# Kernel tuning notes

Measured on AMD Instinct MI355X. Metric: run time of the kernel, lower is better.

## Reference

```python
import jax
import jax.numpy as jnp
from jax import lax

D_MODEL = 1024
BATCH = 16
SEQ = 256
DEPTH = 4
DEC_BATCH = 8
DEC_SEQ = 4096
PAST_LEN = 256

GRID_W = 64
EPS = 1e-6
ROPE_BASE = 10000.0
BLOCK = 128
NEG_INF = -1e30
D_RNN = 1024
RNN_BLOCKS = 8
RNN_BW = D_RNN // RNN_BLOCKS
CONV_W = 4
CONV_LEFT = (CONV_W - 1) // 2
LRU_C = 8.0
MLA_HEADS = 8
MLA_NOPE = 64
MLA_ROPE = 32
MLA_V = 64
Q_LORA = 384
KV_LORA = 256
MLA_WIDTH = MLA_HEADS * MLA_V
SWA_HEADS = 8
SWA_KV_HEADS = 2
SWA_GROUPS = SWA_HEADS // SWA_KV_HEADS
SWA_HD = 64
WINDOW = 128
SWA_WIDTH = SWA_HEADS * SWA_HD
N_BRANCH = 3
D_IN = (2 * D_RNN + Q_LORA + KV_LORA + MLA_ROPE + MLA_WIDTH
        + SWA_HEADS * SWA_HD + 2 * SWA_KV_HEADS * SWA_HD + SWA_WIDTH + N_BRANCH * D_MODEL)


def _in_split_points():
    sizes = (D_RNN, D_RNN, Q_LORA, KV_LORA, MLA_ROPE, MLA_WIDTH, SWA_HEADS * SWA_HD,
             SWA_KV_HEADS * SWA_HD, SWA_KV_HEADS * SWA_HD, SWA_WIDTH, N_BRANCH * D_MODEL)
    pts, acc = [], 0
    for s in sizes[:-1]:
        acc += s
        pts.append(acc)
    return pts


def rmsnorm(x, g):
    xf = x.astype(jnp.float32)
    y = xf * lax.rsqrt(jnp.mean(xf * xf, axis=-1, keepdims=True) + EPS)
    return (y * g.astype(jnp.float32)).astype(x.dtype)


def axial_rope_tables(n_tok, rot_dim):
    rows = n_tok // GRID_W
    row = jnp.repeat(jnp.arange(rows, dtype=jnp.float32), GRID_W)
    col = jnp.tile(jnp.arange(GRID_W, dtype=jnp.float32), rows)
    half = rot_dim // 2
    freqs = ROPE_BASE ** (-jnp.arange(0, half, 2, dtype=jnp.float32) / half)
    ang_r = row[:, None] * freqs[None, :]
    ang_c = col[:, None] * freqs[None, :]
    ang = jnp.concatenate([ang_r, ang_r, ang_c, ang_c], axis=-1)
    return jnp.cos(ang), jnp.sin(ang)


def apply_rope(x, cos, sin):
    r = x.shape[-1]
    q = r // 4
    rot = jnp.concatenate([-x[..., q:2 * q], x[..., :q], -x[..., 3 * q:], x[..., 2 * q:3 * q]], axis=-1)
    shape = (1, x.shape[1]) + (1,) * (x.ndim - 3) + (r,)
    return x * cos.reshape(shape).astype(x.dtype) + rot * sin.reshape(shape).astype(x.dtype)


def centred_conv(x, w, b):
    L = x.shape[1]
    xp = jnp.pad(x, ((0, 0), (CONV_LEFT, CONV_W - 1 - CONV_LEFT), (0, 0)))
    acc = xp[:, 0:L] * w[0]
    for k in range(1, CONV_W):
        acc = acc + xp[:, k:k + L] * w[k]
    return acc + b


def rglru_scan(x, h0, w_a, b_a, w_i, b_i, lam, reverse):
    B, L, _ = x.shape
    xb = x.reshape(B, L, RNN_BLOCKS, RNN_BW)
    r = jax.nn.sigmoid((jnp.einsum("blnc,ncd->blnd", xb, w_a).reshape(B, L, D_RNN) + b_a).astype(jnp.float32))
    i = jax.nn.sigmoid((jnp.einsum("blnc,ncd->blnd", xb, w_i).reshape(B, L, D_RNN) + b_i).astype(jnp.float32))
    log_a = LRU_C * r * jax.nn.log_sigmoid(lam.astype(jnp.float32))
    a = jnp.exp(log_a)
    u = jnp.sqrt(-jnp.expm1(2.0 * log_a)) * i * x.astype(jnp.float32)

    def combine(e1, e2):
        return (e1[0] * e2[0], e2[0] * e1[1] + e2[1])

    a_cum, h = lax.associative_scan(combine, (a, u), reverse=reverse, axis=1)
    return (h + a_cum * h0.astype(jnp.float32)[:, None, :]).astype(x.dtype)


def rglru_branch(x_rnn, h0_f, h0_b, p):
    xc = centred_conv(x_rnn, p["conv_w"], p["conv_b"])
    h_f = rglru_scan(xc, h0_f, p["lru_wa"][0], p["lru_ba"][0], p["lru_wi"][0], p["lru_bi"][0], p["lru_lam"][0], False)
    h_b = rglru_scan(xc, h0_b, p["lru_wa"][1], p["lru_ba"][1], p["lru_wi"][1], p["lru_bi"][1], p["lru_lam"][1], True)
    return h_f, h_b


def mla_q(c_q, p):
    B, L = c_q.shape[:2]
    q = (rmsnorm(c_q, p["mla_q_norm"]) @ p["mla_w_uq"]).reshape(B, L, MLA_HEADS, MLA_NOPE + MLA_ROPE)
    return q[..., :MLA_NOPE], q[..., MLA_NOPE:]


def mla_kv_up(ckv, p):
    B, L = ckv.shape[:2]
    kv = (ckv @ p["mla_w_ukv"]).reshape(B, L, MLA_HEADS, MLA_NOPE + MLA_V)
    return kv[..., :MLA_NOPE], kv[..., MLA_NOPE:]


def mla_attend(q_nope, q_rope, k_nope, k_rope, v):
    B, Lq = q_nope.shape[:2]
    nb = Lq // BLOCK
    scale = (MLA_NOPE + MLA_ROPE) ** -0.5
    qn = q_nope.reshape(B, nb, BLOCK, MLA_HEADS, MLA_NOPE).swapaxes(0, 1)
    qr = q_rope.reshape(B, nb, BLOCK, MLA_HEADS, MLA_ROPE).swapaxes(0, 1)

    def block(args):
        qn_b, qr_b = args
        s = jnp.einsum("bqhd,bkhd->bhqk", qn_b, k_nope) + jnp.einsum("bqhr,bkr->bhqk", qr_b, k_rope)
        pr = jax.nn.softmax(s.astype(jnp.float32) * scale, axis=-1).astype(v.dtype)
        return jnp.einsum("bhqk,bkhd->bqhd", pr, v)

    o = lax.map(block, (qn, qr))
    return o.swapaxes(0, 1).reshape(B, Lq, MLA_WIDTH)


def sink_softmax(s, sink):
    sk = jnp.broadcast_to(sink.astype(jnp.float32).reshape(1, SWA_KV_HEADS, SWA_GROUPS, 1, 1), s.shape[:-1] + (1,))
    return jax.nn.softmax(jnp.concatenate([s, sk], axis=-1), axis=-1)[..., :-1]


def swa_context(q, k, v, sink):
    B, L = q.shape[:2]
    nb = L // BLOCK
    scale = SWA_HD ** -0.5
    qb = q.reshape(B, nb, BLOCK, SWA_KV_HEADS, SWA_GROUPS, SWA_HD).swapaxes(0, 1)

    def block(q_b):
        s = jnp.einsum("bqhgd,bkhd->bhgqk", q_b, k).astype(jnp.float32) * scale
        pr = sink_softmax(s, sink).astype(v.dtype)
        return jnp.einsum("bhgqk,bkhd->bqhgd", pr, v)

    o = lax.map(block, qb)
    return o.swapaxes(0, 1).reshape(B, L, SWA_WIDTH)


def swa_latent(q, k, v, k_ctx, v_ctx, sink):
    B, N = q.shape[:2]
    Lc = k_ctx.shape[1]
    nb = N // BLOCK
    scale = SWA_HD ** -0.5
    pad = ((0, 0), (BLOCK, BLOCK), (0, 0), (0, 0))
    kp = jnp.pad(k, pad)
    vp = jnp.pad(v, pad)
    qb = q.reshape(B, nb, BLOCK, SWA_KV_HEADS, SWA_GROUPS, SWA_HD).swapaxes(0, 1)
    offs = jnp.arange(3 * BLOCK)
    band = jnp.abs(jnp.arange(BLOCK)[:, None] + BLOCK - offs[None, :]) <= WINDOW
    ctx_ok = jnp.ones((BLOCK, Lc), dtype=bool)

    def block(args):
        n, q_b = args
        start = n * BLOCK
        k_b = lax.dynamic_slice_in_dim(kp, start, 3 * BLOCK, axis=1)
        v_b = lax.dynamic_slice_in_dim(vp, start, 3 * BLOCK, axis=1)
        kpos = start - BLOCK + offs
        valid = jnp.concatenate([band & ((kpos >= 0) & (kpos < N))[None, :], ctx_ok], axis=1)
        k_all = jnp.concatenate([k_b, k_ctx], axis=1)
        v_all = jnp.concatenate([v_b, v_ctx], axis=1)
        s = jnp.einsum("bqhgd,bkhd->bhgqk", q_b, k_all).astype(jnp.float32) * scale
        s = jnp.where(valid, s, NEG_INF)
        pr = sink_softmax(s, sink).astype(v.dtype)
        return jnp.einsum("bhgqk,bkhd->bqhgd", pr, v_all)

    o = lax.map(block, (jnp.arange(nb), qb))
    return o.swapaxes(0, 1).reshape(B, N, SWA_WIDTH)


def mix_inputs(x, cond, p):
    mod = jax.nn.silu(cond) @ p["w_mod"] + p["b_mod"]
    shift, scale, gate = jnp.split(mod, 3, axis=-1)
    h = rmsnorm(x, p["g_norm"]) * (1 + scale[:, None, :]) + shift[:, None, :]
    parts = jnp.split(h @ p["w_in"], _in_split_points(), axis=-1)
    return gate, parts


def merge_branches(y_rnn, y_mla, y_swa, g_rnn, g_mla, g_swa, merge_logits, p):
    B, L, _ = y_rnn.shape
    m = jax.nn.sigmoid(merge_logits.astype(jnp.float32)).astype(y_rnn.dtype).reshape(B, L, N_BRANCH, D_MODEL)
    u = (m[:, :, 0] * ((y_rnn * jax.nn.silu(g_rnn)) @ p["w_br_rnn"])
         + m[:, :, 1] * ((y_mla * jax.nn.silu(g_mla)) @ p["w_br_mla"])
         + m[:, :, 2] * ((y_swa * jax.nn.silu(g_swa)) @ p["w_br_swa"]))
    return u @ p["w_out"]


def context_layer(x, cond, p):
    B, L, _ = x.shape
    gate, (x_rnn, g_rnn, c_q, c_kv, k_rope, g_mla, q_s, k_s, v_s, g_swa, merge_logits) = mix_inputs(x, cond, p)
    zeros = jnp.zeros((B, D_RNN), x.dtype)
    h_f, h_b = rglru_branch(x_rnn, zeros, zeros, p)
    y_rnn = h_f + h_b
    ckv = rmsnorm(c_kv, p["mla_kv_norm"])
    q_nope, q_rope = mla_q(c_q, p)
    k_nope, v_m = mla_kv_up(ckv, p)
    y_mla = mla_attend(q_nope, q_rope, k_nope, k_rope, v_m)
    q = q_s.reshape(B, L, SWA_KV_HEADS, SWA_GROUPS, SWA_HD)
    k = k_s.reshape(B, L, SWA_KV_HEADS, SWA_HD)
    v = v_s.reshape(B, L, SWA_KV_HEADS, SWA_HD)
    y_swa = swa_context(q, k, v, p["swa_sink"])
    out = merge_branches(y_rnn, y_mla, y_swa, g_rnn, g_mla, g_swa, merge_logits, p)
    x = x + gate[:, None, :] * out
    h_state = jnp.stack([h_f[:, -1], h_b[:, 0]], axis=1)
    return x, ckv, k_rope, k, v, h_state


def latent_layer(x, cond, ckv_ctx, krope_ctx, k_ctx, v_ctx, h_ctx, cos_m, sin_m, cos_s, sin_s, p):
    B, N, _ = x.shape
    gate, (x_rnn, g_rnn, c_q, c_kv, k_rope, g_mla, q_s, k_s, v_s, g_swa, merge_logits) = mix_inputs(x, cond, p)
    h_f, h_b = rglru_branch(x_rnn, h_ctx[:, 0], h_ctx[:, 1], p)
    y_rnn = h_f + h_b
    ckv = rmsnorm(c_kv, p["mla_kv_norm"])
    q_nope, q_rope = mla_q(c_q, p)
    q_rope = apply_rope(q_rope, cos_m, sin_m)
    k_rope_l = apply_rope(k_rope, cos_m, sin_m)
    k_nope_l, v_l = mla_kv_up(ckv, p)
    k_nope_c, v_c = mla_kv_up(ckv_ctx, p)
    y_mla = mla_attend(q_nope, q_rope,
                       jnp.concatenate([k_nope_c, k_nope_l], axis=1),
                       jnp.concatenate([krope_ctx, k_rope_l], axis=1),
                       jnp.concatenate([v_c, v_l], axis=1))
    q = apply_rope(q_s.reshape(B, N, SWA_KV_HEADS, SWA_GROUPS, SWA_HD), cos_s, sin_s)
    k = apply_rope(k_s.reshape(B, N, SWA_KV_HEADS, SWA_HD), cos_s, sin_s)
    v = v_s.reshape(B, N, SWA_KV_HEADS, SWA_HD)
    y_swa = swa_latent(q, k, v, k_ctx, v_ctx, p["swa_sink"])
    out = merge_branches(y_rnn, y_mla, y_swa, g_rnn, g_mla, g_swa, merge_logits, p)
    return x + gate[:, None, :] * out


def setup_inputs(seed: int = 0) -> dict:
    key = jax.random.key(seed)
    ks = iter(jax.random.split(key, 40))

    def nrm(shape, scale=1.0):
# ... rest of the reference not shown
```

## Files before the change

kernel.hip:

```cpp
#include <hip/hip_runtime.h>
#include <hip/hip_cooperative_groups.h>
#include <cstdio>
#include <cstdint>
namespace cg = cooperative_groups;

#ifndef PROBE
#define PROBE 0
#endif
#ifndef MEGA
#define MEGA 1
#endif

typedef unsigned short u16;
using bf16x8 = __attribute__((ext_vector_type(8))) short;
using f32x4 = __attribute__((ext_vector_type(4))) float;
using f32x16 = __attribute__((ext_vector_type(16))) float;
typedef __bf16 bf2_t __attribute__((ext_vector_type(2)));
typedef float f2_t __attribute__((ext_vector_type(2)));
#define DI __device__ __forceinline__

__device__ const float TAB_M[1024] = {
  1.00000000e+00f, 0.00000000e+00f, 1.00000000e+00f, 0.00000000e+00f, 1.00000000e+00f, 0.00000000e+00f, 1.00000000e+00f, 0.00000000e+00f,
  1.00000000e+00f, 0.00000000e+00f, 1.00000000e+00f, 0.00000000e+00f, 1.00000000e+00f, 0.00000000e+00f, 1.00000000e+00f, 0.00000000e+00f,
  5.40302277e-01f, 8.41470957e-01f, 9.50415254e-01f, 3.10983598e-01f, 9.95004177e-01f, 9.98334214e-02f, 9.99500036e-01f, 3.16175036e-02f,
// ... 281 lines not shown
  9.28664625e-01f, 3.70920479e-01f, 9.77255106e-01f, 2.12067112e-01f, 9.92788672e-01f, 1.19877554e-01f, 9.97717679e-01f, 6.75232038e-02f,
  9.99278069e-01f, 3.79908569e-02f, 9.99771714e-01f, 2.13673431e-02f, 9.99927819e-01f, 1.20163653e-02f, 9.99977171e-01f, 6.75741071e-03f,
  2.66642928e-01f, 9.63795364e-01f, -9.98210371e-01f, 5.98003156e-02f, 9.72865343e-01f, -2.31372014e-01f, 7.94808388e-01f, 6.06860459e-01f,
  -7.25932240e-01f, -6.87766254e-01f, -5.82933903e-01f, 8.12519610e-01f, 3.31136853e-01f, 9.43582714e-01f, 7.68994927e-01f, 6.39254928e-01f,
  9.24909055e-01f, 3.80188406e-01f, 9.76047099e-01f, 2.17559248e-01f, 9.92404640e-01f, 1.23016424e-01f, 9.97596025e-01f, 6.92973137e-02f,
  9.99239624e-01f, 3.89901139e-02f, 9.99759495e-01f, 2.19295528e-02f, 9.99923944e-01f, 1.23325698e-02f, 9.99975979e-01f, 6.93523418e-03f,
  -6.66938066e-01f, 7.45113134e-01f, -8.76379430e-01f, -4.81621295e-01f, 9.96578991e-01f, 8.26458037e-02f, 6.74925625e-01f, 7.37885714e-01f,
  -6.53643608e-01f, -7.56802499e-01f, -6.27679706e-01f, 7.78471708e-01f, 3.01137596e-01f, 9.53580678e-01f, 7.57506192e-01f, 6.52827978e-01f,
  9.21060979e-01f, 3.89418334e-01f, 9.74808276e-01f, 2.23044485e-01f, 9.92010653e-01f, 1.26154065e-01f, 9.97471273e-01f, 7.10712075e-02f,
  9.99200106e-01f, 3.99893373e-02f, 9.99747038e-01f, 2.24917568e-02f, 9.99920011e-01f, 1.26487734e-02f, 9.99974728e-01f, 7.11305765e-03f,
  -9.87339258e-01f, -1.58622667e-01f, -4.84639406e-01f, -8.74714017e-01f, 9.21462357e-01f, 3.88467699e-01f, 5.33756077e-01f, 8.45638454e-01f,
  -5.74824035e-01f, -8.18277061e-01f, -6.70441091e-01f, 7.41962790e-01f, 2.70837069e-01f, 9.62625206e-01f, 7.45777905e-01f, 6.66194677e-01f,
  9.17120814e-01f, 3.98609310e-01f, 9.73538578e-01f, 2.28522688e-01f, 9.91606772e-01f, 1.29290432e-01f, 9.97343302e-01f, 7.28448778e-02f,
  9.99159634e-01f, 4.09885161e-02f, 9.99734223e-01f, 2.30539497e-02f, 9.99915957e-01f, 1.29649751e-02f, 9.99973416e-01f, 7.29088066e-03f,
  -3.99985313e-01f, -9.16521549e-01f, 5.63609414e-02f, -9.98410463e-01f, 7.54965365e-01f, 6.55764699e-01f, 3.75752151e-01f, 9.26720202e-01f,
  -4.90260571e-01f, -8.71575892e-01f, -7.11082935e-01f, 7.03108132e-01f, 2.40265876e-01f, 9.70707119e-01f, 7.33813822e-01f, 6.79350674e-01f,
  9.13088918e-01f, 4.07760441e-01f, 9.72238123e-01f, 2.33993664e-01f, 9.91192937e-01f, 1.32425532e-01f, 9.97212172e-01f, 7.46183172e-02f,
  9.99118149e-01f, 4.19876575e-02f, 9.99721110e-01f, 2.36161388e-02f, 9.99911785e-01f, 1.32811759e-02f, 9.99972105e-01f, 7.46870413e-03f,
  5.55113316e-01f, -8.31774771e-01f, 5.80003142e-01f, -8.14614236e-01f, 5.13598442e-01f, 8.58030677e-01f, 2.05897167e-01f, 9.78573620e-01f,
  -4.00799006e-01f, -9.16166008e-01f, -7.49476731e-01f, 6.62030637e-01f, 2.09454417e-01f, 9.77818429e-01f, 7.21617639e-01f, 6.92291796e-01f,
  9.08965766e-01f, 4.16870773e-01f, 9.70906913e-01f, 2.39457220e-01f, 9.90769207e-01f, 1.35559291e-01f, 9.97077882e-01f, 7.63915181e-02f,
  9.99075651e-01f, 4.29867506e-02f, 9.99707639e-01f, 2.41783205e-02f, 9.99907553e-01f, 1.35973748e-02f, 9.99970794e-01f, 7.64652714e-03f,
  9.99843299e-01f, 1.77019257e-02f, 9.25014675e-01f, -3.79931390e-01f, 2.21298173e-01f, 9.75206196e-01f, 2.95478199e-02f, 9.99563396e-01f,
  -3.07332784e-01f, -9.51602101e-01f, -7.85501122e-01f, 6.18860185e-01f, 1.78433523e-01f, 9.83951986e-01f, 7.09193349e-01f, 7.05014050e-01f,
  9.04751658e-01f, 4.25939471e-01f, 9.69545007e-01f, 2.44913206e-01f, 9.90335584e-01f, 1.38691694e-01f, 9.96940494e-01f, 7.81644881e-02f,
  9.99032140e-01f, 4.39858064e-02f, 9.99693930e-01f, 2.47404929e-02f, 9.99903202e-01f, 1.39135728e-02f, 9.99969363e-01f, 7.82434922e-03f,
  5.25321960e-01f, 8.50903511e-01f, 9.85138178e-01f, 1.71763569e-01f, -9.29481089e-02f, 9.95670974e-01f, -1.47732988e-01f, 9.89027262e-01f,
  -2.10795805e-01f, -9.77530122e-01f, -8.19042206e-01f, 5.73733270e-01f, 1.47234216e-01f, 9.89101648e-01f, 6.96544766e-01f, 7.17513323e-01f,
  9.00447130e-01f, 4.34965521e-01f, 9.68152404e-01f, 2.50361472e-01f, 9.89892066e-01f, 1.41822711e-01f, 9.96799886e-01f, 7.99371973e-02f,
  9.98987675e-01f, 4.49848175e-02f, 9.99679863e-01f, 2.53026579e-02f, 9.99898732e-01f, 1.42297689e-02f, 9.99967992e-01f, 8.00217129e-03f,
  -4.32177931e-01f, 9.01788354e-01f, 7.41858006e-01f, 6.70557022e-01f, -3.97976756e-01f, 9.17395473e-01f, -3.20354372e-01f, 9.47297752e-01f,
  -1.12152621e-01f, -9.93690968e-01f, -8.49993885e-01f, 5.26792526e-01f, 1.15887694e-01f, 9.93262351e-01f, 6.83675885e-01f, 7.29785740e-01f,
  8.96052480e-01f, 4.43948090e-01f, 9.66729224e-01f, 2.55801797e-01f, 9.89438653e-01f, 1.44952312e-01f, 9.96656179e-01f, 8.17096606e-02f,
  9.98942196e-01f, 4.59837839e-02f, 9.99665439e-01f, 2.58648153e-02f, 9.99894202e-01f, 1.45459641e-02f, 9.99966562e-01f, 8.17999430e-03f,
  -9.92335498e-01f, 1.23573124e-01f, 2.70098448e-01f, 9.62832689e-01f, -6.63538277e-01f, 7.48142362e-01f, -4.82871950e-01f, 8.75690997e-01f,
  -1.23883775e-02f, -9.99923289e-01f, -8.78258407e-01f, 4.78186339e-01f, 8.44252855e-02f, 9.96429801e-01f, 6.70590878e-01f, 7.41827428e-01f,
  8.91568303e-01f, 4.52886283e-01f, 9.65275466e-01f, 2.61234075e-01f, 9.88975346e-01f, 1.48080453e-01f, 9.96509314e-01f, 8.34818557e-02f,
  9.98895705e-01f, 4.69827019e-02f, 9.99650776e-01f, 2.64269635e-02f, 9.99889553e-01f, 1.48621574e-02f, 9.99965072e-01f, 8.35781638e-03f,
  -6.40144348e-01f, -7.68254638e-01f, -2.84846604e-01f, 9.58573103e-01f, -8.63296509e-01f, 5.04697084e-01f, -6.30159974e-01f, 7.76465356e-01f,
  8.74991715e-02f, -9.96164620e-01f, -9.03746367e-01f, 4.28068399e-01f, 5.28784581e-02f, 9.98600960e-01f, 6.57293737e-01f, 7.53634512e-01f,
  8.86994898e-01f, 4.61779177e-01f, 9.63791192e-01f, 2.66658038e-01f, 9.88502085e-01f, 1.51207119e-01f, 9.96359289e-01f, 8.52537975e-02f,
  9.98848200e-01f, 4.79815714e-02f, 9.99635756e-01f, 2.69891042e-02f, 9.99884784e-01f, 1.51783489e-02f, 9.99963582e-01f, 8.53563752e-03f,
  3.00592542e-01f, -9.53752637e-01f, -7.52063990e-01f, 6.59090102e-01f, -9.77442741e-01f, 2.11200655e-01f, -7.57573068e-01f, 6.52750373e-01f,
  1.86512470e-01f, -9.82452571e-01f, -9.26377118e-01f, 3.76597136e-01f, 2.12787576e-02f, 9.99773562e-01f, 6.43788815e-01f, 7.65203178e-01f,
  8.82332861e-01f, 4.70625877e-01f, 9.62276459e-01f, 2.72073567e-01f, 9.88018990e-01f, 1.54332280e-01f, 9.96206105e-01f, 8.70254710e-02f,
  9.98799741e-01f, 4.89803962e-02f, 9.99620378e-01f, 2.75512375e-02f, 9.99879956e-01f, 1.54945394e-02f, 9.99962032e-01f, 8.71345960e-03f,
  9.64965999e-01f, -2.62374848e-01f, -9.87659097e-01f, 1.56619072e-01f, -9.94656444e-01f, -1.03240460e-01f, -8.61092687e-01f, 5.08447945e-01f,
  2.83662200e-01f, -9.58924294e-01f, -9.46079254e-01f, 3.23935270e-01f, -1.03422189e-02f, 9.99946535e-01f, 6.30080283e-01f, 7.76529968e-01f,
  8.77582550e-01f, 4.79425550e-01f, 9.60731268e-01f, 2.77480543e-01f, 9.87526000e-01f, 1.57455891e-01f, 9.96049762e-01f, 8.87968615e-02f,
  9.98750269e-01f, 4.99791689e-02f, 9.99604762e-01f, 2.81133596e-02f, 9.99875009e-01f, 1.58107281e-02f, 9.99960482e-01f, 8.89127981e-03f,
  7.42154181e-01f, 6.70229197e-01f, -9.19073522e-01f, -3.94086063e-01f, -9.13230121e-01f, -4.07444149e-01f, -9.37454224e-01f, 3.48108500e-01f,
  3.77977669e-01f, -9.25814748e-01f, -9.62790370e-01f, 2.70249337e-01f, -4.19528559e-02f, 9.99119580e-01f, 6.16172493e-01f, 7.87611187e-01f,
  8.72744501e-01f, 4.88177240e-01f, 9.59155679e-01f, 2.82878697e-01f, 9.87023175e-01f, 1.60577938e-01f, 9.95890260e-01f, 9.05679762e-02f,
  9.98699784e-01f, 5.09778969e-02f, 9.99588788e-01f, 2.86754742e-02f, 9.99869943e-01f, 1.61269177e-02f, 9.99958873e-01f, 9.06910095e-03f,
  -1.62990779e-01f, 9.86627579e-01f, -5.67430019e-01f, -8.23421597e-01f, -7.41239965e-01f, -6.71240151e-01f, -9.84248459e-01f, 1.76790684e-01f,
  4.68516916e-01f, -8.83454502e-01f, -9.76457715e-01f, 2.15709001e-01f, -7.35215396e-02f, 9.97293651e-01f, 6.02069914e-01f, 7.98443377e-01f,
  8.67819190e-01f, 4.96880114e-01f, 9.57549810e-01f, 2.88267940e-01f, 9.86510456e-01f, 1.63698375e-01f, 9.95727658e-01f, 9.23388004e-02f,
  9.98648286e-01f, 5.19765690e-02f, 9.99572515e-01f, 2.92375814e-02f, 9.99864817e-01f, 1.64431017e-02f, 9.99957263e-01f, 9.24692024e-03f,
  -9.18282807e-01f, 3.95925164e-01f, -4.10281904e-02f, -9.99157965e-01f, -4.95741814e-01f, -8.68469954e-01f, -1.00000000e+00f, -1.03020677e-04f,
  5.54374516e-01f, -8.32267344e-01f, -9.87038016e-01f, 1.60486728e-01f, -1.05016708e-01f, 9.94470477e-01f, 5.87776959e-01f, 8.09023023e-01f,
  8.62807095e-01f, 5.05533338e-01f, 9.55913603e-01f, 2.93648034e-01f, 9.85987842e-01f, 1.66817173e-01f, 9.95561838e-01f, 9.41093415e-02f,
  9.98595834e-01f, 5.29751927e-02f, 9.99555886e-01f, 2.97996756e-02f, 9.99859571e-01f, 1.67592876e-02f, 9.99955595e-01f, 9.42474138e-03f,
  -8.29309821e-01f, -5.58789074e-01f, 4.98009592e-01f, -8.67171526e-01f, -2.01079622e-01f, -9.79574919e-01f, -9.84212041e-01f, -1.76993474e-01f,
  6.34692967e-01f, -7.72764444e-01f, -9.94497895e-01f, 1.04756832e-01f, -1.36406869e-01f, 9.90652919e-01f, 5.73298037e-01f, 8.19346905e-01f,
  8.57708693e-01f, 5.14135957e-01f, 9.54247177e-01f, 2.99018890e-01f, 9.85455394e-01f, 1.69934288e-01f, 9.95392919e-01f, 9.58795771e-02f,
  9.98542368e-01f, 5.39737605e-02f, 9.99538958e-01f, 3.03617641e-02f, 9.99854207e-01f, 1.70754679e-02f, 9.99953866e-01f, 9.60256159e-03f,
  2.21267566e-02f, -9.99755144e-01f, 8.83669317e-01f, -4.68111664e-01f, 1.13521777e-01f, -9.93535519e-01f, -9.37382519e-01f, -3.48301649e-01f,
  7.08669782e-01f, -7.05540299e-01f, -9.98813629e-01f, 4.86960001e-02f, -1.67660639e-01f, 9.85844791e-01f, 5.58637917e-01f, 8.29411685e-01f,
  8.52524519e-01f, 5.22687256e-01f, 9.52550590e-01f, 3.04380238e-01f, 9.84913111e-01f, 1.73049718e-01f, 9.95220840e-01f, 9.76495072e-02f,
  9.98487890e-01f, 5.49722798e-02f, 9.99521732e-01f, 3.09238415e-02f, 9.99848783e-01f, 1.73916500e-02f, 9.99952197e-01f, 9.78038087e-03f,
  8.53220105e-01f, -5.21551013e-01f, 9.97174621e-01f, 7.51182064e-02f, 4.16867077e-01f, -9.08967435e-01f, -8.60988438e-01f, -5.08624554e-01f,
  7.75565803e-01f, -6.31266713e-01f, -9.99971747e-01f, -7.51878507e-03f, -1.98746875e-01f, 9.80050862e-01f, 5.43801069e-01f, 8.39214146e-01f,
  8.47255111e-01f, 5.31186223e-01f, 9.50823903e-01f, 3.09731960e-01f, 9.84360933e-01f, 1.76163420e-01f, 9.95045662e-01f, 9.94191393e-02f,
  9.98432398e-01f, 5.59707358e-02f, 9.99504209e-01f, 3.14859077e-02f, 9.99843180e-01f, 1.77078284e-02f, 9.99950409e-01f, 9.95820016e-03f,
  8.99866819e-01f, 4.36164767e-01f, 8.03569078e-01f, 5.95211506e-01f, 6.78870201e-01f, -7.34258294e-01f, -7.57439196e-01f, -6.52905703e-01f,
  8.34712923e-01f, -5.50685287e-01f, -9.97968495e-01f, -6.37097955e-02f, -2.29634270e-01f, 9.73276973e-01f, 5.28792322e-01f, 8.48751247e-01f,
  8.41901004e-01f, 5.39632022e-01f, 9.49067116e-01f, 3.15073937e-01f, 9.83798921e-01f, 1.79275364e-01f, 9.94867265e-01f, 1.01188451e-01f,
  9.98375952e-01f, 5.69691435e-02f, 9.99486327e-01f, 3.20479684e-02f, 9.99837577e-01f, 1.80240069e-02f, 9.99948621e-01f, 1.01360194e-02f,
  1.19180135e-01f, 9.92872655e-01f, 3.62476677e-01f, 9.31992829e-01f, 8.73550534e-01f, -4.86733496e-01f, -6.30000710e-01f, -7.76594579e-01f,
  8.85519624e-01f, -4.64602023e-01f, -9.92810190e-01f, -1.19699396e-01f, -2.60292053e-01f, 9.65529919e-01f, 5.13616323e-01f, 8.58020008e-01f,
  8.36462677e-01f, 5.48023939e-01f, 9.47280347e-01f, 3.20405900e-01f, 9.83227074e-01f, 1.82385504e-01f, 9.94685769e-01f, 1.02957435e-01f,
  9.98318493e-01f, 5.79674877e-02f, 9.99468148e-01f, 3.26100141e-02f, 9.99831796e-01f, 1.83401816e-02f, 9.99946833e-01f, 1.03138378e-02f,
  -7.71080196e-01f, 6.36738002e-01f, -1.90249100e-01f, 9.81735826e-01f, 9.81602073e-01f, -1.90938011e-01f, -4.82692331e-01f, -8.75790000e-01f,
  9.27478492e-01f, -3.73876572e-01f, -9.84513164e-01f, -1.75310582e-01f, -2.90689558e-01f, 9.56817448e-01f, 4.98277903e-01f, 8.67017388e-01f,
  8.30940723e-01f, 5.56361020e-01f, 9.45463598e-01f, 3.25727791e-01f, 9.82645452e-01f, 1.85493827e-01f, 9.94501114e-01f, 1.04726106e-01f,
  9.98260021e-01f, 5.89657798e-02f, 9.99449670e-01f, 3.31720486e-02f, 9.99825954e-01f, 1.86563563e-02f, 9.99944985e-01f, 1.04916561e-02f,
  -9.52412963e-01f, -3.04810613e-01f, -6.84381902e-01f, 7.29123712e-01f, 9.92308319e-01f, 1.23790950e-01f, -3.20159167e-01f, -9.47363734e-01f,
  9.60170269e-01f, -2.79415488e-01f, -9.73103702e-01f, -2.30367512e-01f, -3.20796400e-01f, 9.47148204e-01f, 4.82782036e-01f, 8.75740528e-01f,
  8.25335622e-01f, 5.64642429e-01f, 9.43616986e-01f, 3.31039310e-01f, 9.82053936e-01f, 1.88600287e-01f, 9.94313300e-01f, 1.06494442e-01f,
  9.98200536e-01f, 5.99640086e-02f, 9.99430835e-01f, 3.37340795e-02f, 9.99819994e-01f, 1.89725272e-02f, 9.99943078e-01f, 1.06694745e-02f,
  -2.58101642e-01f, -9.66117799e-01f, -9.67739642e-01f, 2.51952261e-01f, 9.04607594e-01f, 4.26245421e-01f, -1.47529200e-01f, -9.89057720e-01f,
  9.83268440e-01f, -1.82162598e-01f, -9.58617806e-01f, -2.84696162e-01f, -3.50582451e-01f, 9.36531842e-01f, 4.67133403e-01f, 8.84186864e-01f,
  8.19648027e-01f, 5.72867453e-01f, 9.41740453e-01f, 3.36340427e-01f, 9.81452644e-01f, 1.91704854e-01f, 9.94122326e-01f, 1.08262435e-01f,
  9.98140097e-01f, 6.09621815e-02f, 9.99411702e-01f, 3.42960916e-02f, 9.99813974e-01f, 1.92886982e-02f, 9.99941170e-01f, 1.08472919e-02f,
  6.73507154e-01f, -7.39180684e-01f, -9.53050017e-01f, -3.02812874e-01f, 7.27198064e-01f, 6.86427653e-01f, 2.97537707e-02f, -9.99557257e-01f,
  9.96542096e-01f, -8.30891207e-02f, -9.41101313e-01f, -3.38124752e-01f, -3.80017966e-01f, 9.24979091e-01f, 4.51337039e-01f, 8.92353535e-01f,
  8.13878477e-01f, 5.81035137e-01f, 9.39834237e-01f, 3.41630876e-01f, 9.80841517e-01f, 1.94807529e-01f, 9.93928254e-01f, 1.10030092e-01f,
  9.98078644e-01f, 6.19602874e-02f, 9.99392271e-01f, 3.48580964e-02f, 9.99807835e-01f, 1.96048655e-02f, 9.99939203e-01f, 1.10251084e-02f,
  9.85896587e-01f, 1.67355701e-01f, -6.44837022e-01f, -7.64320076e-01f, 4.77671444e-01f, 8.78538549e-01f, 2.06098333e-01f, -9.78531301e-01f,
  9.99858618e-01f, 1.68140903e-02f, -9.20609534e-01f, -3.90484393e-01f, -4.09073502e-01f, 9.12501454e-01f, 4.35397953e-01f, 9.00238097e-01f,
  8.08027506e-01f, 5.89144766e-01f, 9.37898219e-01f, 3.46910536e-01f, 9.80220556e-01f, 1.97908238e-01f, 9.93731022e-01f, 1.11797392e-01f,
  9.98016179e-01f, 6.29583374e-02f, 9.99372482e-01f, 3.54200937e-02f, 9.99801576e-01f, 1.99210308e-02f, 9.99937236e-01f, 1.12029258e-02f,
};

constexpr int T_ALL = 36864, T_CTX = 4096;
constexpr int NLAYER = 4;
constexpr float EPS = 1e-6f;
constexpr int LK_LAT = 4352;

struct Params {
  const float* x_prompt; const float* x_sample; const float* cache_ckv; const float* cache_krope;
  const float* cache_k; const float* cache_v; const float* state; const float* c; const float* c_ctx;
  const float* w_mod; const float* b_mod; const float* g_norm; const float* w_in; const float* conv_w; const float* conv_b;
  const float* lru_wa; const float* lru_ba; const float* lru_wi; const float* lru_bi; const float* lru_lam;
  const float* q_norm; const float* w_uq; const float* kv_norm; const float* w_ukv; const float* sink;
  const float* w_br_rnn; const float* w_br_mla; const float* w_br_swa; const float* w_out; const float* final_norm;
  float* out; char* ws;
};

constexpr size_t AL(size_t x) { return (x + 255) & ~(size_t)255; }
constexpr size_t O_WINA = 0;
constexpr size_t O_WINB = O_WINA + AL((size_t)2560 * 1024 * 2);
constexpr size_t O_WLRU = O_WINB + AL((size_t)5120 * 1024 * 2);
constexpr size_t O_WUQ = O_WLRU + AL((size_t)4096 * 128 * 2);
constexpr size_t O_WUKVG = O_WUQ + AL((size_t)768 * 384 * 2);
constexpr size_t O_WUKVR = O_WUKVG + AL((size_t)1024 * 256 * 2);
constexpr size_t O_WBRR = O_WUKVR + AL((size_t)1024 * 256 * 2);
constexpr size_t O_WBRM = O_WBRR + AL((size_t)1024 * 1024 * 2);
constexpr size_t O_WBRS = O_WBRM + AL((size_t)1024 * 512 * 2);
constexpr size_t O_WOUT = O_WBRS + AL((size_t)1024 * 512 * 2);
constexpr size_t O_MOD = O_WOUT + AL((size_t)1024 * 1024 * 2);
constexpr size_t O_H = O_MOD + AL((size_t)4 * 9 * 3072 * 4);
constexpr size_t O_XR = O_H + AL((size_t)T_ALL * 1024 * 2);
constexpr size_t O_CQ = O_XR + AL((size_t)T_ALL * 1024 * 2);
constexpr size_t O_CKV = O_CQ + AL((size_t)T_ALL * 384 * 2);
constexpr size_t O_CKVC = O_CKV + AL((size_t)T_ALL * 256 * 2);
constexpr size_t O_KRL = O_CKVC + AL((size_t)2048 * 256 * 2);
constexpr size_t O_KRC = O_KRL + AL((size_t)8 * LK_LAT * 32 * 2);
constexpr size_t O_QS = O_KRC + AL((size_t)16 * 256 * 32 * 2);
constexpr size_t O_KS = O_QS + AL((size_t)T_ALL * 512 * 2);
constexpr size_t O_KSC = O_KS + AL((size_t)T_ALL * 128 * 2);
constexpr size_t O_VTSL = O_KSC + AL((size_t)8 * 256 * 128 * 2);
constexpr size_t O_VTSC = O_VTSL + AL((size_t)8 * 2 * 64 * 4096 * 2);
constexpr size_t O_VTSCC = O_VTSC + AL((size_t)16 * 2 * 64 * 256 * 2);
constexpr size_t O_Q = O_VTSCC + AL((size_t)8 * 2 * 64 * 256 * 2);
constexpr size_t O_KNL = O_Q + AL((size_t)T_ALL * 768 * 2);
constexpr size_t O_KNC = O_KNL + AL((size_t)8 * 8 * LK_LAT * 64 * 2);
constexpr size_t O_VTL = O_KNC + AL((size_t)16 * 8 * 256 * 64 * 2);
constexpr size_t O_VTC = O_VTL + AL((size_t)8 * 8 * 64 * LK_LAT * 2);
constexpr size_t O_YRNN = O_VTC + AL((size_t)16 * 8 * 64 * 256 * 2);
static_assert(O_YRNN - O_KS >= (size_t)2 * T_ALL * 1024 * 2, "merge-gate buffers do not fit");
constexpr size_t O_SUM = O_YRNN + AL((size_t)T_ALL * 1024 * 2);
constexpr size_t O_BAR = O_SUM + AL((size_t)8 * 8 * 2 * 16 * 256 * 4);
constexpr size_t O_W2 = O_BAR + 256;
constexpr size_t WS_NEED = O_W2 + O_MOD;

constexpr size_t OUT_CKV = (size_t)T_ALL * 1024;
constexpr size_t OUT_KROPE = OUT_CKV + (size_t)16 * 4 * 256 * 256;
constexpr size_t OUT_SK = OUT_KROPE + (size_t)16 * 4 * 256 * 32;
constexpr size_t OUT_SV = OUT_SK + (size_t)16 * 4 * 256 * 128;
constexpr size_t OUT_RG = OUT_SV + (size_t)16 * 4 * 256 * 128;

#define SB() __builtin_amdgcn_sched_barrier(0)
#define MB() asm volatile("" ::: "memory")
DI int tid() { int t = threadIdx.x; asm volatile("" : "+v"(t)); return t; }
DI int xcd_map(int base) {
  const int g = gridDim.x;
  if (g & 7) return base + blockIdx.x;
  return base + (blockIdx.x & 7) * (g >> 3) + (blockIdx.x >> 3);
}
#define LANEVARS const int t = tid(), lane = t & 63, w = t >> 6, wr = w >> 1, wc = w & 1; const int c16 = lane & 15, g4 = lane >> 4; (void)wr; (void)wc; (void)c16; (void)g4;
DI float bf2f(u16 v) { return __uint_as_float(((unsigned)v) << 16); }
DI unsigned pack2(float a, float b) {
  f2_t v = {a, b};
  bf2_t r = __builtin_convertvector(v, bf2_t);
  return __builtin_bit_cast(unsigned, r);
}
DI u16 f2bf(float a) { return (u16)(pack2(a, 0.f) & 0xffffu); }
DI float sigmoidf_(float x) { return 1.f / (1.f + __expf(-x)); }
DI float wave_sum(float v) {
#pragma unroll
  for (int o = 32; o > 0; o >>= 1) v += __shfl_xor(v, o);
  return v;
}
DI int perm32(int p) { return (p & 7) | ((p & 8) << 1) | ((p & 16) >> 1); }
DI const float* xin_row(const Params& p, int l, int row) {
  if (l == 0) return row < T_CTX ? p.x_prompt + (size_t)row * 1024 : p.x_sample + (size_t)(row - T_CTX) * 1024;
  return p.out + (size_t)row * 1024;
}
template <class T> DI T* wsp(const Params& p, size_t off) { return (T*)(p.ws + off); }
DI u16* wsw(const Params& p, int l, size_t off) { return (u16*)(p.ws + ((l & 1) ? O_W2 : 0) + off); }

template <int NJ>
DI void gemm_tile_t(const u16* A, int lda, const u16* B, int ldb, int K,
                    f32x4 (&acc)[4][NJ], char* smem) {
  const int t = tid(), lane = t & 63, w = t >> 6, wr = w >> 1, wc = w & 1;
  const int lr = t >> 3, slot = t & 7;
  const int c16 = lane & 15, g4 = lane >> 4;
  const int gch = slot ^ ((lr >> 1) & 7);
  const u16* ap = A + (size_t)lr * lda + gch * 8;
  const u16* bp = B + (size_t)lr * ldb + gch * 8;
  char* sdst = smem + t * 16;
#define DMA16(gp, lp) __builtin_amdgcn_global_load_lds((const unsigned*)(gp), (unsigned*)(lp), 16, 0, 0)
#define STAGE(base, ko) { DMA16(ap + (ko), (base)); DMA16(ap + (size_t)32 * lda + (ko), (base) + 4096); \
    DMA16(ap + (size_t)64 * lda + (ko), (base) + 8192); DMA16(ap + (size_t)96 * lda + (ko), (base) + 12288); \
    DMA16(bp + (ko), (base) + 16384); DMA16(bp + (size_t)32 * ldb + (ko), (base) + 16384 + 4096); \
    if (NJ > 2) { DMA16(bp + (size_t)64 * ldb + (ko), (base) + 16384 + 8192); DMA16(bp + (size_t)96 * ldb + (ko), (base) + 16384 + 12288); } }
  const int nk = K >> 6;
  const int arow = (wr * 64 + c16) * 128, brow = (wc * (16 * NJ) + c16) * 128;
  const int sw = (c16 >> 1) & 7;
  int kk = 0;
  STAGE(sdst, kk * 64)
  __syncthreads();
  for (int kt = 0; kt < nk; ++kt) {
    char* cur = smem + (kt & 1) * 32768;
    kk = (kk + 1 == nk) ? 0 : kk + 1;
    if (kt + 1 < nk) { char* nxt = sdst + ((kt + 1) & 1) * 32768; STAGE(nxt, kk * 64) }
#pragma unroll
    for (int ks = 0; ks < 2; ++ks) {
      bf16x8 af[4], bfr[NJ];
      const int ch = ((ks * 4 + g4) ^ sw) << 4;
#pragma unroll
      for (int i = 0; i < 4; ++i) af[i] = *(const bf16x8*)(cur + arow + i * 2048 + ch);
#pragma unroll
      for (int i = 0; i < NJ; ++i) bfr[i] = *(const bf16x8*)(cur + 16384 + brow + i * 2048 + ch);
#pragma unroll
      for (int i = 0; i < 4; ++i)
#pragma unroll
        for (int j = 0; j < NJ; ++j)
          acc[i][j] = __builtin_amdgcn_mfma_f32_16x16x32_bf16(af[i], bfr[j], acc[i][j], 0, 0, 0);
    }
    SB();
    __syncthreads();
  }
#undef STAGE
#undef DMA16
}
DI void gemm_tile(const u16* A, int lda, const u16* B, int ldb, int K,
                  f32x4 (&acc)[4][4], char* smem) {
  gemm_tile_t<4>(A, lda, B, ldb, K, acc, smem);
}
DI void zero_acc(f32x4 (&acc)[4][4]) {
#pragma unroll
  for (int i = 0; i < 4; ++i)
#pragma unroll
    for (int j = 0; j < 4; ++j) acc[i][j] = f32x4{0.f, 0.f, 0.f, 0.f};
}

struct TokTile { int g0; int is_ctx; int b; int p0; };
DI TokTile tok_tile(int mt) {
  TokTile r; r.g0 = mt * 128;
  if (r.g0 < T_CTX) { r.is_ctx = 1; r.b = r.g0 >> 8; r.p0 = r.g0 & 255; }
  else { r.is_ctx = 0; r.b = (r.g0 - T_CTX) >> 12; r.p0 = (r.g0 - T_CTX) & 4095; }
  return r;
}

DI void phase_mod(const Params& p, char* smem) {
  float* s_silu = (float*)smem;
  float* s_part = (float*)(smem + 36864);
  float* MOD = wsp<float>(p, O_MOD);
  const int t = tid();
  for (int i = t; i < 9 * 1024; i += 256) {
    float v = (i < 8192) ? p.c[i] : p.c_ctx[i - 8192];
    s_silu[i] = v * sigmoidf_(v);
  }
  __syncthreads();
  const int kg = t >> 6, cl = t & 63;
  for (int u = blockIdx.x; u < 4 * 48; u += gridDim.x) {
    const int l = u / 48, cb = u % 48;
    const int n = cb * 64 + cl;
    float acc[9];
#pragma unroll
    for (int ci = 0; ci < 9; ++ci) acc[ci] = 0.f;
    const float* wp = p.w_mod + ((size_t)l * 1024 + kg * 256) * 3072 + n;
    for (int k = 0; k < 256; ++k) {
      float wv = wp[(size_t)k * 3072];
#pragma unroll
      for (int ci = 0; ci < 9; ++ci) acc[ci] += s_silu[ci * 1024 + kg * 256 + k] * wv;
    }
#pragma unroll
    for (int ci = 0; ci < 9; ++ci) s_part[(kg * 9 + ci) * 64 + cl] = acc[ci];
    __syncthreads();
    for (int idx = t; idx < 9 * 64; idx += 256) {
      int ci = idx >> 6, c2 = idx & 63;
      float s = s_part[(0 * 9 + ci) * 64 + c2] + s_part[(1 * 9 + ci) * 64 + c2] + s_part[(2 * 9 + ci) * 64 + c2] +
                s_part[(3 * 9 + ci) * 64 + c2];
      MOD[((size_t)l * 9 + ci) * 3072 + cb * 64 + c2] = s + p.b_mod[l * 3072 + cb * 64 + c2];
    }
    __syncthreads();
  }
}

template <class F> DI void conv_job(u16* dst, int N, int K, F src) {
  const int total = N * (K >> 3);
  for (int idx = blockIdx.x * 256 + tid(); idx < total; idx += gridDim.x * 256) {
    const int n = idx % N, kb = idx / N;
    float v[8];
#pragma unroll
    for (int j = 0; j < 8; ++j) v[j] = src(kb * 8 + j, n);
    uint4 o;
    o.x = pack2(v[0], v[1]); o.y = pack2(v[2], v[3]); o.z = pack2(v[4], v[5]); o.w = pack2(v[6], v[7]);
    *(uint4*)(dst + (size_t)n * K + kb * 8) = o;
  }
}

DI void convert_weights(const Params& p, int l) {
  {
// ... 699 lines not shown
      u16* dst; int ld, cb;
      if (nt < 8) { dst = wsp<u16>(p, O_YRNN); ld = 1024; cb = nt * 128; }
      else if (nt < 12) { dst = wsp<u16>(p, O_CQ); ld = 512; cb = (nt - 8) * 128; }
      else { dst = wsp<u16>(p, O_QS); ld = 512; cb = (nt - 12) * 128; }
#pragma unroll
      for (int i = 0; i < 4; ++i)
#pragma unroll
        for (int j = 0; j < 4; ++j)
#pragma unroll
          for (int e = 0; e < 4; ++e) {
            const int g = g0 + wr * 64 + i * 16 + g4 * 4 + e;
            u16* d = dst + (size_t)g * ld + cb + wc * 64 + j * 16 + c16;
            const float gv = acc[i][j][e];
            *d = f2bf(bf2f(*d) * gv * sigmoidf_(gv));
            if (e == 3) SB();
          }
    } else {
      const int br = (nt - 16) >> 3, cb = ((nt - 16) & 7) * 128;
      u16* dst = br == 0 ? wsp<u16>(p, O_XR) : wsp<u16>(p, O_KS) + (size_t)(br - 1) * T_ALL * 1024;
#pragma unroll
      for (int i = 0; i < 4; ++i)
#pragma unroll
        for (int j = 0; j < 4; ++j)
#pragma unroll
          for (int e = 0; e < 4; ++e) {
            const int g = g0 + wr * 64 + i * 16 + g4 * 4 + e;
            dst[(size_t)g * 1024 + cb + wc * 64 + j * 16 + c16] = f2bf(sigmoidf_(acc[i][j][e]));
            if (e == 3) SB();
          }
    }
  }
}

DI void phase_merge(const Params& p, int l, char* smem) {
  u16* U = wsp<u16>(p, O_H);
  for (int base = 0; base < 288 * 8; base += gridDim.x) {
    const int tile = xcd_map(base);
    if (tile >= 288 * 8) continue;
    const int mt = tile >> 3, nt = tile & 7;
    const int g0 = mt * 128;
    f32x4 u[4][4];
    zero_acc(u);
    for (int br = 0; br < 3; ++br) {
      f32x4 acc[4][4];
      zero_acc(acc);
      const u16* Z; const u16* WT; int kz; const u16* M;
      if (br == 0) { Z = wsp<u16>(p, O_YRNN) + (size_t)g0 * 1024; WT = wsw(p, l, O_WBRR) + (size_t)nt * 128 * 1024; kz = 1024; M = wsp<u16>(p, O_XR); }
      else if (br == 1) { Z = wsp<u16>(p, O_CQ) + (size_t)g0 * 512; WT = wsw(p, l, O_WBRM) + (size_t)nt * 128 * 512; kz = 512; M = wsp<u16>(p, O_KS); }
      else { Z = wsp<u16>(p, O_QS) + (size_t)g0 * 512; WT = wsw(p, l, O_WBRS) + (size_t)nt * 128 * 512; kz = 512; M = wsp<u16>(p, O_KS) + (size_t)T_ALL * 1024; }
      gemm_tile(Z, kz, WT, kz, kz, acc, smem);
      LANEVARS
#pragma unroll
      for (int i = 0; i < 4; ++i)
#pragma unroll
        for (int j = 0; j < 4; ++j)
#pragma unroll
          for (int e = 0; e < 4; ++e) {
            const int g = g0 + wr * 64 + i * 16 + g4 * 4 + e;
            u[i][j][e] += bf2f(M[(size_t)g * 1024 + nt * 128 + wc * 64 + j * 16 + c16]) * acc[i][j][e];
            if (e == 3) SB();
          }
    }
    LANEVARS
#pragma unroll
    for (int i = 0; i < 4; ++i)
#pragma unroll
      for (int j = 0; j < 4; ++j)
#pragma unroll
        for (int e = 0; e < 4; ++e) {
          const int g = g0 + wr * 64 + i * 16 + g4 * 4 + e;
          U[(size_t)g * 1024 + nt * 128 + wc * 64 + j * 16 + c16] = f2bf(u[i][j][e]);
        }
  }
}

DI void phase_out(const Params& p, int l, char* smem) {
  const u16* U = wsp<u16>(p, O_H);
  const u16* W = wsw(p, l, O_WOUT);
  const float* MOD = wsp<float>(p, O_MOD) + (size_t)l * 9 * 3072;
  for (int base = 0; base < 288 * 8; base += gridDim.x) {
    const int tile = xcd_map(base);
    if (tile >= 288 * 8) continue;
    const int mt = tile >> 3, nt = tile & 7;
    const int g0 = mt * 128;
    const int ci = g0 < T_CTX ? 8 : ((g0 - T_CTX) >> 12);
    f32x4 acc[4][4];
    zero_acc(acc);
    gemm_tile(U + (size_t)g0 * 1024, 1024, W + (size_t)nt * 128 * 1024, 1024, 1024, acc, smem);
    LANEVARS
#pragma unroll
    for (int j = 0; j < 4; ++j) {
      const int col = nt * 128 + wc * 64 + j * 16 + c16;
      const float gt = MOD[ci * 3072 + 2048 + col];
#pragma unroll
      for (int i = 0; i < 4; ++i)
#pragma unroll
        for (int e = 0; e < 4; ++e) {
          const int g = g0 + wr * 64 + i * 16 + g4 * 4 + e;
          const float xo = xin_row(p, l, g)[col];
          p.out[(size_t)g * 1024 + col] = xo + gt * acc[i][j][e];
          if (e == 3) SB();
        }
    }
  }
}

DI void phase_final(const Params& p) {
  const int t = tid(), lane = t & 63, w = t >> 6;
  for (int row = blockIdx.x * 4 + w; row < T_ALL; row += gridDim.x * 4) {
    float* x = p.out + (size_t)row * 1024;
    float4 v[4];
    float ss = 0.f;
#pragma unroll
    for (int i = 0; i < 4; ++i) {
      v[i] = *(const float4*)(x + i * 256 + lane * 4);
      ss += v[i].x * v[i].x + v[i].y * v[i].y + v[i].z * v[i].z + v[i].w * v[i].w;
    }
    ss = wave_sum(ss);
    const float rs = rsqrtf(ss * (1.f / 1024.f) + EPS);
#pragma unroll
    for (int i = 0; i < 4; ++i) {
      const int c = i * 256 + lane * 4;
      const float4 g = *(const float4*)(p.final_norm + c);
      float4 o = {v[i].x * rs * g.x, v[i].y * rs * g.y, v[i].z * rs * g.z, v[i].w * rs * g.w};
      *(float4*)(x + c) = o;
    }
  }
}

constexpr int NPHASE_PER_LAYER = 7;
DI void run_phase(const Params& p, int ph, char* smem) {
  if (ph == 0) { phase_mod(p, smem); return; }
  if (ph == 1 + NLAYER * NPHASE_PER_LAYER) { phase_final(p); return; }
  const int l = (ph - 1) / NPHASE_PER_LAYER, s = (ph - 1) % NPHASE_PER_LAYER;
  switch (s) {
    case 0: phase_prep(p, l); break;
    case 1: phase_gemmA(p, l, smem); break;
    case 2: phase_qkv(p, l, smem); break;
    case 3: phase_mix(p, l, smem); break;
    case 4: phase_gate(p, l, smem); break;
    case 5: phase_merge(p, l, smem); break;
    default: phase_out(p, l, smem); break;
  }
}
constexpr int NPHASE = 2 + NLAYER * NPHASE_PER_LAYER;

#if MEGA
DI Params launder(const Params& p) {
  size_t z = 0;
  asm volatile("" : "+s"(z));
  Params q = p; q.ws = p.ws + z; q.out = p.out + z;
  return q;
}
DI void fast_barrier(unsigned* ctr, unsigned& epoch) {
  asm volatile("s_waitcnt vmcnt(0)" ::: "memory");
  __syncthreads();
  epoch += gridDim.x;
  if (threadIdx.x == 0) {
    __builtin_amdgcn_fence(__ATOMIC_RELEASE, "agent");
    asm volatile("s_waitcnt vmcnt(0)" ::: "memory");
    __hip_atomic_fetch_add(ctr, 1u, __ATOMIC_RELAXED, __HIP_MEMORY_SCOPE_AGENT);
    unsigned spins = 0;
    while (__hip_atomic_load(ctr, __ATOMIC_RELAXED, __HIP_MEMORY_SCOPE_AGENT) < epoch) {
      __builtin_amdgcn_s_sleep(1);
      if (++spins > (1u << 22)) break;
    }
    __builtin_amdgcn_fence(__ATOMIC_ACQUIRE, "agent");
    asm volatile("s_waitcnt vmcnt(0)" ::: "memory");
  }
  __syncthreads();
}
#define GSYNC() fast_barrier(bar_ctr, bar_epoch)
__global__ void __launch_bounds__(256, 2) mega_kernel(Params p) {
  __shared__ __attribute__((aligned(16))) char smem[66048];
  cg::grid_group grid = cg::this_grid();
  unsigned* bar_ctr = (unsigned*)(p.ws + O_BAR);
  unsigned bar_epoch = 0;
  phase_mod(launder(p), smem);
  convert_weights(launder(p), 0);
  grid.sync();
  for (int l = 0; l < NLAYER; ++l) {
    phase_prep(launder(p), l);
    GSYNC();
#if PROBE == 1
    phase_prep(launder(p), l);
    GSYNC();
#endif
    phase_gemmA(launder(p), l, smem);
    GSYNC();
#if PROBE == 2
    phase_gemmA(launder(p), l, smem);
    GSYNC();
#endif
    phase_qkv(launder(p), l, smem);
    GSYNC();
    phase_mix(launder(p), l, smem);
    if (l + 1 < NLAYER) convert_weights(launder(p), l + 1);
    GSYNC();
    phase_gate(launder(p), l, smem);
    GSYNC();
    phase_merge(launder(p), l, smem);
    GSYNC();
#if PROBE == 3
    phase_merge(launder(p), l, smem);
    GSYNC();
#endif
    phase_out(launder(p), l, smem);
    GSYNC();
  }
  phase_final(launder(p));
}

#else
__global__ void __launch_bounds__(256, 2) phase_kernel(Params p, int ph) {
  __shared__ __attribute__((aligned(16))) char smem[66048];
  run_phase(p, ph, smem);
}

#endif
extern "C" void kernel_launch(void* const* d_in, const int* in_sizes, int n_in, void* d_out, int out_size, void* d_ws,
                              size_t ws_size, hipStream_t stream) {
  Params p{};
  const float** pp = (const float**)&p;
  for (int i = 0; i < 30; ++i) pp[i] = (const float*)d_in[i];
  p.out = (float*)d_out;
  p.ws = (char*)d_ws;
  if (ws_size < WS_NEED) fprintf(stderr, "workspace too small: %zu < %zu\n", ws_size, (size_t)WS_NEED);
#if MEGA
  static int grid_blocks = 0;
  if (!grid_blocks) {
    int dev = 0, cus = 0, per_cu = 0;
    hipGetDevice(&dev);
    hipDeviceGetAttribute(&cus, hipDeviceAttributeMultiprocessorCount, dev);
    hipOccupancyMaxActiveBlocksPerMultiprocessor(&per_cu, mega_kernel, 256, 0);
    if (per_cu > 2) per_cu = 2;
    grid_blocks = cus * per_cu;
  }
  (void)hipMemsetAsync((char*)d_ws + O_BAR, 0, 256, stream);
  void* args[] = {&p};
  hipError_t e = hipLaunchCooperativeKernel((void*)mega_kernel, dim3(grid_blocks), dim3(256), args, 0, stream);
  if (e != hipSuccess) fprintf(stderr, "cooperative launch failed: %s (grid %d)\n", hipGetErrorString(e), grid_blocks);
#else
  for (int ph = 0; ph < NPHASE; ++ph) phase_kernel<<<512, 256, 0, stream>>>(p, ph);
#endif
}
```

Measured before the change: 12.92 ms.

## Replace flat grid barrier with hierarchical per-XCC two-level barrier

Replaces the single global atomic counter barrier with a two-level barrier. Blocks first arrive on a per-XCC counter. The last arriver in each XCC then arrives on a top-level counter and releases its XCC through a per-XCC generation word. The XCC id comes from a hardware register, and a census after the initial grid sync counts blocks per XCC. The goal is to cut contention on one cross-die atomic and the polling traffic during the many phase barriers, at the cost of an extra hop and more barrier state to zero.

Result: faster. 12.02 ms (-7.0%).

```diff
diff --git a/kernel.hip b/kernel.hip
--- a/kernel.hip
+++ b/kernel.hip
@@ -457,7 +457,8 @@
 static_assert(O_YRNN - O_KS >= (size_t)2 * T_ALL * 1024 * 2, "merge-gate buffers do not fit");
 constexpr size_t O_SUM = O_YRNN + AL((size_t)T_ALL * 1024 * 2);
 constexpr size_t O_BAR = O_SUM + AL((size_t)8 * 8 * 2 * 16 * 256 * 4);
-constexpr size_t O_W2 = O_BAR + 256;
+constexpr size_t BAR_BYTES = 16384;
+constexpr size_t O_W2 = O_BAR + BAR_BYTES;
 constexpr size_t WS_NEED = O_W2 + O_MOD;
 
 constexpr size_t OUT_CKV = (size_t)T_ALL * 1024;
@@ -1463,33 +1464,60 @@
   Params q = p; q.ws = p.ws + z; q.out = p.out + z;
   return q;
 }
-DI void fast_barrier(unsigned* ctr, unsigned& epoch) {
+struct XBar { unsigned* base; unsigned xcc; unsigned nloc; unsigned nx; };
+#define XB_CENSUS(j) (64 * (j))
+#define XB_XSUB(j) (1024 + 64 * (j))
+#define XB_XGEN(j) (2048 + 64 * (j))
+#define XB_TOP 3072
+#define XB_TOPGEN 3136
+DI unsigned xb_ld(unsigned* p) { return __hip_atomic_load(p, __ATOMIC_RELAXED, __HIP_MEMORY_SCOPE_AGENT); }
+DI unsigned xb_add(unsigned* p, unsigned v) { return __hip_atomic_fetch_add(p, v, __ATOMIC_RELAXED, __HIP_MEMORY_SCOPE_AGENT); }
+DI void xbar_post(XBar& xb, unsigned* base) {
+  xb.base = base; xb.nloc = 0; xb.nx = 0;
+  xb.xcc = (unsigned)__builtin_amdgcn_s_getreg((3 << 11) | 20) & 0xFu;
+  if (threadIdx.x == 0) xb_add(&base[XB_CENSUS(xb.xcc)], 1u);
+}
+DI void xbar_census(XBar& xb) {
+  unsigned nx = 0;
+  for (int j = 0; j < 16; ++j) nx += xb_ld(&xb.base[XB_CENSUS(j)]) ? 1u : 0u;
+  xb.nx = nx; xb.nloc = xb_ld(&xb.base[XB_CENSUS(xb.xcc)]);
+}
+DI void xbar_sync(const XBar& xb) {
   asm volatile("s_waitcnt vmcnt(0)" ::: "memory");
   __syncthreads();
-  epoch += gridDim.x;
   if (threadIdx.x == 0) {
-    __builtin_amdgcn_fence(__ATOMIC_RELEASE, "agent");
-    asm volatile("s_waitcnt vmcnt(0)" ::: "memory");
-    __hip_atomic_fetch_add(ctr, 1u, __ATOMIC_RELAXED, __HIP_MEMORY_SCOPE_AGENT);
-    unsigned spins = 0;
-    while (__hip_atomic_load(ctr, __ATOMIC_RELAXED, __HIP_MEMORY_SCOPE_AGENT) < epoch) {
-      __builtin_amdgcn_s_sleep(1);
-      if (++spins > (1u << 22)) break;
-    }
-    __builtin_amdgcn_fence(__ATOMIC_ACQUIRE, "agent");
-    asm volatile("s_waitcnt vmcnt(0)" ::: "memory");
+    unsigned* bar = xb.base;
+    const unsigned old = xb_add(&bar[XB_XSUB(xb.xcc)], 1u);
+    const unsigned gen = old / xb.nloc;
+    if (old + 1u == (gen + 1u) * xb.nloc) {
+      __builtin_amdgcn_fence(__ATOMIC_RELEASE, "agent");
+      asm volatile("s_waitcnt vmcnt(0)" ::: "memory");
+      const unsigned og = xb_add(&bar[XB_TOP], 1u);
+      const unsigned tg = og / xb.nx;
+      if (og + 1u == (tg + 1u) * xb.nx) xb_add(&bar[XB_TOPGEN], 1u);
+      else { unsigned sp = 0; while (xb_ld(&bar[XB_TOPGEN]) == tg) { __builtin_amdgcn_s_sleep(1); if (++sp > (1u << 22)) break; } }
+      __builtin_amdgcn_fence(__ATOMIC_ACQUIRE, "agent");
+      xb_add(&bar[XB_XGEN(xb.xcc)], 1u);
+      asm volatile("s_waitcnt vmcnt(0)" ::: "memory");
+    } else {
+      unsigned sp = 0;
+      while (xb_ld(&bar[XB_XGEN(xb.xcc)]) == gen) { __builtin_amdgcn_s_sleep(1); if (++sp > (1u << 22)) break; }
+      __builtin_amdgcn_fence(__ATOMIC_ACQUIRE, "agent");
+      asm volatile("s_waitcnt vmcnt(0)" ::: "memory");
+    }
   }
   __syncthreads();
 }
-#define GSYNC() fast_barrier(bar_ctr, bar_epoch)
+#define GSYNC() xbar_sync(xb)
 __global__ void __launch_bounds__(256, 2) mega_kernel(Params p) {
   __shared__ __attribute__((aligned(16))) char smem[66048];
   cg::grid_group grid = cg::this_grid();
-  unsigned* bar_ctr = (unsigned*)(p.ws + O_BAR);
-  unsigned bar_epoch = 0;
+  XBar xb;
+  xbar_post(xb, (unsigned*)(p.ws + O_BAR));
   phase_mod(launder(p), smem);
   convert_weights(launder(p), 0);
   grid.sync();
+  xbar_census(xb);
   for (int l = 0; l < NLAYER; ++l) {
     phase_prep(launder(p), l);
     GSYNC();
@@ -1547,7 +1575,7 @@
     if (per_cu > 2) per_cu = 2;
     grid_blocks = cus * per_cu;
   }
-  (void)hipMemsetAsync((char*)d_ws + O_BAR, 0, 256, stream);
+  (void)hipMemsetAsync((char*)d_ws + O_BAR, 0, BAR_BYTES, stream);
   void* args[] = {&p};
   hipError_t e = hipLaunchCooperativeKernel((void*)mega_kernel, dim3(grid_blocks), dim3(256), args, 0, stream);
   if (e != hipSuccess) fprintf(stderr, "cooperative launch failed: %s (grid %d)\n", hipGetErrorString(e), grid_blocks);
```
